# Kernel tuning notes

Measured on AMD Instinct MI355X. Metric: run time of the kernel, lower is better.

## Reference

```python
"""Hybrid diffusion / flow-matching backbone over latent tokens with an un-noised context prefix.

Inputs:  x (BATCH, SEQ, D_MODEL) noisy latent tokens on a GRID_W-wide grid, c (BATCH, D_MODEL) per-sample
         conditioning, ctx (BATCH, CTX_LEN, D_MODEL) context tokens, c_ctx (D_MODEL,) learned context
         conditioning, plus per-layer weights.
Output:  (BATCH, SEQ, D_MODEL) final-RMSNormed latent stream.
Even layers: one combined input projection split into 4 Fourier heads (real part of a 2-D DFT over
(positions, head channels)) and 8-query / 2-kv-head windowed attention (+-128 tokens, per-head sink,
2-D axial rotary on latents, all context keys in the same softmax); outputs concatenated -> one output
projection. Odd layers: multi-scale centred pooling mixer (windows 2/4/8/16 on four channel groups).
Every layer ends with a SwiGLU FFN. All sub-layers use RMSNorm + adaLN shift/scale/gate.
"""
import jax, jax.numpy as jnp
from jax import lax
import numpy as np


D_MODEL = 1024
BATCH = 8
SEQ = 4096
DEPTH = 4

GRID_W = 64
CTX_LEN = 256
EPS = 1e-6

FOURIER_HEADS = 4
FOURIER_HEAD_DIM = D_MODEL // 8
FOURIER_WIDTH = FOURIER_HEADS * FOURIER_HEAD_DIM
HEAD_DIM = 64
N_Q_HEADS = (D_MODEL // 2) // HEAD_DIM
N_KV_HEADS = 2
GQA_GROUP = N_Q_HEADS // N_KV_HEADS
ATTN_WIDTH = N_Q_HEADS * HEAD_DIM
KV_WIDTH = N_KV_HEADS * HEAD_DIM
Q_END = FOURIER_WIDTH + ATTN_WIDTH
IN_WIDTH = Q_END + 2 * KV_WIDTH
MIX_WIDTH = FOURIER_WIDTH + ATTN_WIDTH
WINDOW = 128
BLOCK = 128
ROPE_THETA = 10000.0
POOL_WINDOWS = (2, 4, 8, 16)
POOL_GROUP = D_MODEL // len(POOL_WINDOWS)
FFN_HIDDEN = ((-(-8 * D_MODEL // 3)) + 255) // 256 * 256
N_EVEN = (DEPTH + 1) // 2
N_ODD = DEPTH // 2


def rms_norm(x, g):
    xf = x.astype(jnp.float32)
    y = xf * lax.rsqrt(jnp.mean(xf * xf, axis=-1, keepdims=True) + EPS)
    return (y * g.astype(jnp.float32)).astype(x.dtype)


def ada_mod(cond, w, b):
    m = jax.nn.silu(cond) @ w + b
    return jnp.split(m[..., None, :], 6, axis=-1)


def modulate(h, shift, scale):
    return h * (1 + scale) + shift


def axial_rope_tables(n_tokens):
    rows = n_tokens // GRID_W
    row = jnp.repeat(jnp.arange(rows, dtype=jnp.float32), GRID_W)
    col = jnp.tile(jnp.arange(GRID_W, dtype=jnp.float32), rows)
    n_freq = HEAD_DIM // 4
    inv = ROPE_THETA ** (-jnp.arange(n_freq, dtype=jnp.float32) / n_freq)
    ang = jnp.concatenate([row[:, None] * inv[None], col[:, None] * inv[None]], axis=-1)
    return jnp.cos(ang), jnp.sin(ang)


def apply_rope(x, cos, sin):
    xf = x.astype(jnp.float32).reshape(*x.shape[:-1], HEAD_DIM // 2, 2)
    x1, x2 = xf[..., 0], xf[..., 1]
    c, s = cos[:, None, :], sin[:, None, :]
    out = jnp.stack([x1 * c - x2 * s, x1 * s + x2 * c], axis=-1).reshape(x.shape)
    return out.astype(x.dtype)


def fourier_mix(u):
    B, N, _ = u.shape
    uh = u.astype(jnp.float32).reshape(B, N, FOURIER_HEADS, FOURIER_HEAD_DIM)
    y = jnp.fft.fftn(uh, axes=(1, 3), norm='ortho').real
    return y.reshape(B, N, FOURIER_WIDTH).astype(u.dtype)


def sink_logits(sink, lead_shape):
    s = sink.astype(jnp.float32).reshape(1, N_KV_HEADS, GQA_GROUP, 1, 1)
    return jnp.broadcast_to(s, lead_shape + (1,))


def window_attention(q, k, v, k_ctx, v_ctx, sink):
    B, S = q.shape[:2]
    L = k_ctx.shape[1]
    nb = S // BLOCK
    scale = HEAD_DIM ** -0.5
    pad = ((0, 0), (BLOCK, BLOCK), (0, 0), (0, 0))
    kp, vp = jnp.pad(k, pad), jnp.pad(v, pad)
    qb = q.reshape(B, nb, BLOCK, N_KV_HEADS, GQA_GROUP, HEAD_DIM).transpose(1, 0, 2, 3, 4, 5)

    def one_block(args):
        i, q_i = args
        start = i * BLOCK
        k_i = lax.dynamic_slice_in_dim(kp, start, 3 * BLOCK, axis=1)
        v_i = lax.dynamic_slice_in_dim(vp, start, 3 * BLOCK, axis=1)
        qpos = start + jnp.arange(BLOCK)
        kpos = start - BLOCK + jnp.arange(3 * BLOCK)
        valid = (jnp.abs(kpos[None, :] - qpos[:, None]) <= WINDOW) & (kpos[None, :] >= 0) & (kpos[None, :] < S)
        s_win = jnp.einsum('bqkgd,bjkd->bkgqj', q_i, k_i).astype(jnp.float32) * scale
        s_win = jnp.where(valid[None, None, None], s_win, -jnp.inf)
        s_ctx = jnp.einsum('bqkgd,bckd->bkgqc', q_i, k_ctx).astype(jnp.float32) * scale
        logits = jnp.concatenate([s_win, s_ctx, sink_logits(sink, s_win.shape[:-1])], axis=-1)
        p = jax.nn.softmax(logits, axis=-1)
        p_win = p[..., :3 * BLOCK].astype(v.dtype)
        p_ctx = p[..., 3 * BLOCK:3 * BLOCK + L].astype(v.dtype)
        return (jnp.einsum('bkgqj,bjkd->bqkgd', p_win, v_i)
                + jnp.einsum('bkgqc,bckd->bqkgd', p_ctx, v_ctx))

    o = lax.map(one_block, (jnp.arange(nb), qb))
    return o.transpose(1, 0, 2, 3, 4, 5).reshape(B, S, ATTN_WIDTH)


def context_attention(q_c, k_c, v_c, sink):
    B, L = q_c.shape[:2]
    qg = q_c.reshape(B, L, N_KV_HEADS, GQA_GROUP, HEAD_DIM)
    s = jnp.einsum('bqkgd,bckd->bkgqc', qg, k_c).astype(jnp.float32) * HEAD_DIM ** -0.5
    p = jax.nn.softmax(jnp.concatenate([s, sink_logits(sink, s.shape[:-1])], axis=-1), axis=-1)
    p = p[..., :L].astype(v_c.dtype)
    return jnp.einsum('bkgqc,bckd->bqkgd', p, v_c).reshape(B, L, ATTN_WIDTH)


def even_mixer(xn, xcn, w_in, w_out, sink, cos, sin, with_ctx_out):
    B, S, _ = xn.shape
    L = xcn.shape[1]
    proj = xn @ w_in
    f_in = proj[..., :FOURIER_WIDTH]
    q = proj[..., FOURIER_WIDTH:Q_END].reshape(B, S, N_Q_HEADS, HEAD_DIM)
    k = proj[..., Q_END:Q_END + KV_WIDTH].reshape(B, S, N_KV_HEADS, HEAD_DIM)
    v = proj[..., Q_END + KV_WIDTH:].reshape(B, S, N_KV_HEADS, HEAD_DIM)
    q = apply_rope(q, cos, sin)
    k = apply_rope(k, cos, sin)
    kv_c = xcn @ w_in[:, Q_END:]
    k_c = kv_c[..., :KV_WIDTH].reshape(B, L, N_KV_HEADS, HEAD_DIM)
    v_c = kv_c[..., KV_WIDTH:].reshape(B, L, N_KV_HEADS, HEAD_DIM)
    attn = window_attention(q, k, v, k_c, v_c, sink)
    y = jnp.concatenate([fourier_mix(f_in), attn], axis=-1) @ w_out
    if not with_ctx_out:
        return y, None
    fq_c = xcn @ w_in[:, :Q_END]
    f_c = fq_c[..., :FOURIER_WIDTH]
    q_c = fq_c[..., FOURIER_WIDTH:].reshape(B, L, N_Q_HEADS, HEAD_DIM)
    attn_c = context_attention(q_c, k_c, v_c, sink)
    y_c = jnp.concatenate([fourier_mix(f_c), attn_c], axis=-1) @ w_out
    return y, y_c


def pool_mix(h, w_pool, scale):
    B, N, _ = h.shape
    hf = h.astype(jnp.float32)
    csum = jnp.pad(jnp.cumsum(hf, axis=1), ((0, 0), (1, 0), (0, 0)))
    t = np.arange(N)
    outs = []
    for g, w in enumerate(POOL_WINDOWS):
        lo = np.clip(t - w // 2, 0, N)
        hi = np.clip(t + w // 2, 0, N)
        sl = slice(g * POOL_GROUP, (g + 1) * POOL_GROUP)
        cg = csum[..., sl]
        count = jnp.asarray(hi - lo, dtype=jnp.float32)[None, :, None]
        outs.append((cg[:, hi] - cg[:, lo]) / count - hf[..., sl])
    y = jnp.stack(outs, axis=2).astype(h.dtype)
    y = jnp.einsum('bngc,gcd->bngd', y, w_pool).reshape(B, N, D_MODEL)
    return y * scale


def swiglu(h, w1, w3, w2):
    return (jax.nn.silu(h @ w1) * (h @ w3)) @ w2


def setup_inputs(seed: int = 0) -> dict:
    key = jax.random.key(seed)
    ks = jax.random.split(key, 18)
    f32 = jnp.float32

    def nrm(k, shape, s=1.0):
        return s * jax.random.normal(k, shape, f32)

    return {
        'x': nrm(ks[0], (BATCH, SEQ, D_MODEL)),
        'c': nrm(ks[1], (BATCH, D_MODEL)),
        'ctx': nrm(ks[2], (BATCH, CTX_LEN, D_MODEL)),
        'c_ctx': nrm(ks[3], (D_MODEL,)),
        'ada_w': nrm(ks[4], (DEPTH, D_MODEL, 6 * D_MODEL), 0.5 * D_MODEL ** -0.5),
        'ada_b': nrm(ks[5], (DEPTH, 6 * D_MODEL), 0.02),
        'norm_mix_g': 1.0 + nrm(ks[6], (DEPTH, D_MODEL), 0.05),
        'norm_ffn_g': 1.0 + nrm(ks[7], (DEPTH, D_MODEL), 0.05),
        'mix_in_w': nrm(ks[8], (N_EVEN, D_MODEL, IN_WIDTH), D_MODEL ** -0.5),
        'mix_out_w': nrm(ks[9], (N_EVEN, MIX_WIDTH, D_MODEL), MIX_WIDTH ** -0.5),
        'attn_sink': nrm(ks[10], (N_EVEN, N_Q_HEADS), 0.5),
        'pool_w': nrm(ks[11], (N_ODD, len(POOL_WINDOWS), POOL_GROUP, POOL_GROUP), POOL_GROUP ** -0.5),
        'pool_scale': 1.0 + nrm(ks[12], (N_ODD, D_MODEL), 0.1),
        'ffn_w1': nrm(ks[13], (DEPTH, D_MODEL, FFN_HIDDEN), D_MODEL ** -0.5),
        'ffn_w3': nrm(ks[14], (DEPTH, D_MODEL, FFN_HIDDEN), D_MODEL ** -0.5),
        'ffn_w2': nrm(ks[15], (DEPTH, FFN_HIDDEN, D_MODEL), FFN_HIDDEN ** -0.5),
        'final_g': 1.0 + nrm(ks[16], (D_MODEL,), 0.05),
    }


def reference(x, c, ctx, c_ctx, ada_w, ada_b, norm_mix_g, norm_ffn_g, mix_in_w, mix_out_w,
              attn_sink, pool_w, pool_scale, ffn_w1, ffn_w3, ffn_w2, final_g):
    n_tokens = x.shape[1]
    cos, sin = axial_rope_tables(n_tokens)
    last_ctx_reader = max(range(0, DEPTH, 2))
    h, hc = x, ctx
    for layer in range(DEPTH):
        sh1, sc1, g1, sh2, sc2, g2 = ada_mod(c, ada_w[layer], ada_b[layer])
        update_ctx = layer < last_ctx_reader
        need_ctx_in = update_ctx or (layer % 2 == 0 and layer <= last_ctx_reader)
        if need_ctx_in:
            csh1, csc1, cg1, csh2, csc2, cg2 = ada_mod(c_ctx, ada_w[layer], ada_b[layer])
            xcn = modulate(rms_norm(hc, norm_mix_g[layer]), csh1, csc1)
        xn = modulate(rms_norm(h, norm_mix_g[layer]), sh1, sc1)
        j = layer // 2
        if layer % 2 == 0:
            y, y_c = even_mixer(xn, xcn, mix_in_w[j], mix_out_w[j], attn_sink[j], cos, sin, update_ctx)
        else:
            y = pool_mix(xn, pool_w[j], pool_scale[j])
            y_c = pool_mix(xcn, pool_w[j], pool_scale[j]) if update_ctx else None
        h = h + g1 * y
        hn = modulate(rms_norm(h, norm_ffn_g[layer]), sh2, sc2)
        h = h + g2 * swiglu(hn, ffn_w1[layer], ffn_w3[layer], ffn_w2[layer])
        if update_ctx:
            hc = hc + cg1 * y_c
            hcn = modulate(rms_norm(hc, norm_ffn_g[layer]), csh2, csc2)
            hc = hc + cg2 * swiglu(hcn, ffn_w1[layer], ffn_w3[layer], ffn_w2[layer])
    return rms_norm(h, final_g)
```

## Files before the change

kernel.hip:

```cpp
#include <hip/hip_runtime.h>
#include <hip/hip_cooperative_groups.h>
#include <cstdio>
#include <cstdint>
namespace cg = cooperative_groups;

#define LAS __attribute__((address_space(3)))
typedef unsigned short bf16_t;
typedef short bf16x8 __attribute__((ext_vector_type(8)));
typedef short s16x4 __attribute__((ext_vector_type(4)));
typedef float f32x4 __attribute__((ext_vector_type(4)));
typedef float f32x2 __attribute__((ext_vector_type(2)));
typedef float f32x16 __attribute__((ext_vector_type(16)));
typedef unsigned u32x4 __attribute__((ext_vector_type(4)));
typedef unsigned u32x2 __attribute__((ext_vector_type(2)));

constexpr int D = 1024, NB = 8, SEQ = 4096, NLAT = NB * SEQ, CTX = 256, NCTX = NB * CTX, MALL = NLAT + NCTX, FF = 2816, DEPTH = 4;
constexpr int MODW = 6 * D;
constexpr float EPS = 1e-6f;
constexpr float QSCALE = 0.125f * 1.4426950408889634f;
constexpr float LOG2E = 1.4426950408889634f;

constexpr size_t MiB = 1u << 20;
constexpr size_t WS_MOD = 0, WS_ROPE = 1 * MiB, WS_DFT256 = 2 * MiB, WS_HC = 3 * MiB, WS_HB = 11 * MiB, WS_XN = 75 * MiB;
constexpr size_t WS_W13 = 143 * MiB, WS_W2 = 187 * MiB, WS_WQKV = 209 * MiB, WS_WF = 212 * MiB, WS_WO = 216 * MiB, WS_WP = 220 * MiB;
// ... 9 lines not shown
constexpr int LDS_BYTES = 147456;

__device__ __forceinline__ unsigned cvt_pk_bf16(float lo, float hi) { unsigned r; asm volatile("v_cvt_pk_bf16_f32 %0, %1, %2" : "=v"(r) : "v"(lo), "v"(hi)); return r; }
__device__ __forceinline__ float wave_sum(float v) {
#pragma unroll
    for (int o = 1; o < 64; o <<= 1) v += __shfl_xor(v, o);
    return v;
}
__device__ __forceinline__ int opaque_tid() { int t = threadIdx.x; asm volatile("" : "+v"(t)); return t; }
__device__ __forceinline__ f32x4 ld4(const float* p) { return *(const f32x4*)p; }
__device__ __forceinline__ f32x4 ld4(const bf16_t* p) { const u32x2 w = *(const u32x2*)p; return (f32x4){__uint_as_float(w.x << 16), __uint_as_float(w.x & 0xffff0000u), __uint_as_float(w.y << 16), __uint_as_float(w.y & 0xffff0000u)}; }
__device__ __forceinline__ f32x2 ld2(const float* p) { return *(const f32x2*)p; }
__device__ __forceinline__ f32x2 ld2(const bf16_t* p) { const unsigned w = *(const unsigned*)p; return (f32x2){__uint_as_float(w << 16), __uint_as_float(w & 0xffff0000u)}; }
__device__ __forceinline__ float silu_f(float x) { return x * __builtin_amdgcn_rcpf(1.0f + __expf(-x)); }
__device__ __forceinline__ void silu_mul8(f32x4 a0, f32x4 b0, f32x4 a1, f32x4 b1, f32x4& o0, f32x4& o1) {
    const f32x4 t0 = a0 * (-1.4426950408889634f), t1 = a1 * (-1.4426950408889634f);
    f32x4 e0, e1;
#pragma unroll
    for (int j = 0; j < 4; ++j) { e0[j] = __builtin_amdgcn_exp2f(t0[j]); e1[j] = __builtin_amdgcn_exp2f(t1[j]); }
    const f32x4 d0 = e0 + 1.0f, d1 = e1 + 1.0f;
    f32x4 r0, r1;
#pragma unroll
    for (int j = 0; j < 4; ++j) { r0[j] = __builtin_amdgcn_rcpf(d0[j]); r1[j] = __builtin_amdgcn_rcpf(d1[j]); }
    o0 = (a0 * b0) * r0; o1 = (a1 * b1) * r1;
}

namespace pg8 {
constexpr int BM = 256, BK = 64, HALF = 128, HTB = HALF * BK * 2, STAGE_BYTES = 8 * HTB, WGM = 8;
__device__ __forceinline__ int lds_byte(int r, int c) { const int st = (r >> 4) * 2 + (c >> 5), rr = r & 15, cc = c & 31, ob = rr * 64 + cc * 2; return st * 1024 + (ob ^ (((ob >> 9) & 1) << 5)); }
__device__ __forceinline__ void stage_rc(int b, int& R, int& C) { const int st = b / 1024, sb = b % 1024, swz = sb ^ (((sb >> 9) & 1) << 5); R = (st >> 1) * 16 + swz / 64; C = (st & 1) * 32 + (swz % 64) / 2; }
__device__ __forceinline__ int perm32(int rho) { const int n = rho >> 4, i = rho & 15; return 8 * (i >> 2) + 4 * n + (i & 3); }

struct Unit { int pm, pn, z; };
struct Gemm { const bf16_t* A; const bf16_t* Bt; int K, lda, ldb; long sA, sB; };

struct Order {
    int nN, nZ, per, G, vcu, gsh, zfast; unsigned nig, inv;
    __device__ __forceinline__ Order(int nM_, int nN_, int nZ_, int G_, int vcu_, int gsh_, int zfast_ = 0) {
        nN = nN_; nZ = nZ_; per = nM_ * nN_; G = G_; vcu = vcu_; gsh = gsh_; zfast = zfast_; nig = (unsigned)nN_ << gsh_;
        inv = (unsigned)__builtin_amdgcn_readfirstlane((int)((1u << 24) / nig + 1u));
    }
    __device__ __forceinline__ bool next(int i, Unit& u) const {
        const unsigned L = (unsigned)i * (unsigned)G + (unsigned)vcu;
        if (L >= (unsigned)per * (unsigned)nZ) return false;
        unsigned z, w;
        if (nZ == 1) { z = 0u; w = L; }
        else if (zfast) { z = L % (unsigned)nZ; w = L / (unsigned)nZ; }
        else { z = L / (unsigned)per; w = L - z * (unsigned)per; }
        const unsigned gid = (w * inv) >> 24, r = w - gid * nig;
        u.pm = (int)((gid << gsh) + (r & ((1u << gsh) - 1u))); u.pn = (int)(r >> gsh); u.z = (int)z; return true;
    }
};

template <class Epi>
__device__ __forceinline__ void gemm_phase(LAS unsigned char* lds, const Gemm g, const Order& S, const Epi& E) {
    const int tid = opaque_tid(), wid = __builtin_amdgcn_readfirstlane(tid >> 6), lane = tid & 63, wr = wid >> 2, wc = wid & 3, fr = lane & 15, fq = lane >> 4;
    const int K = g.K, nt = K / BK;
    unsigned voffA[2], voffB[2];
#pragma unroll
    for (int i = 0; i < 2; ++i) { int R, C; stage_rc(tid * 16 + i * 8192, R, C); const int Rb = Epi::PERM ? ((R & ~31) + perm32(R & 31)) : R;
        voffA[i] = (unsigned)(R * g.lda + C) * 2u; voffB[i] = (unsigned)(Rb * g.ldb + C) * 2u; }
    const size_t kstep = (size_t)(BK * 2);
    const size_t hstepA = (size_t)HALF * g.lda * 2, hstepB = (size_t)HALF * g.ldb * 2;
    const size_t tstepA = 2 * hstepA, tstepB = 2 * hstepB;
    const unsigned ldsw = (unsigned)wid * 1024u;
    const int aoff = lds_byte(wr * 64 + fr, fq * 8), boff = lds_byte(wc * 32 + fr, fq * 8);
#define PG8_SA(b, h) (((b) * 2 + (h)) * HTB)
#define PG8_SB(b, h) ((4 + (b) * 2 + (h)) * HTB)
#define PG8_STAGE(bufoff, gbase, voff) do { _Pragma("unroll") for (int _i = 0; _i < 2; ++_i) \
        __builtin_amdgcn_global_load_lds((const unsigned*)((const char*)(gbase) + (voff)[_i]), (LAS unsigned*)(lds + (bufoff) + ldsw + _i * 8192), 16, 0, 0); } while (0)
#define PG8_LDA(dst, b, h) do { _Pragma("unroll") for (int m = 0; m < 4; ++m) _Pragma("unroll") for (int k = 0; k < 2; ++k) dst[m][k] = *(const LAS bf16x8*)(lds + PG8_SA(b, h) + aoff + m * 2048 + k * 1024); } while (0)
#define PG8_LDB(dst, b, h) do { _Pragma("unroll") for (int n = 0; n < 2; ++n) _Pragma("unroll") for (int k = 0; k < 2; ++k) dst[n][k] = *(const LAS bf16x8*)(lds + PG8_SB(b, h) + boff + n * 2048 + k * 1024); } while (0)
#define PG8_MMA(ai, bj, At, Bt) do { __builtin_amdgcn_s_setprio(1); _Pragma("unroll") for (int m = 0; m < 4; ++m) _Pragma("unroll") for (int n = 0; n < 2; ++n) _Pragma("unroll") for (int k = 0; k < 2; ++k) \
        acc[ai][bj][m][n] = __builtin_amdgcn_mfma_f32_16x16x32_bf16(Bt[n][k], At[m][k], acc[ai][bj][m][n], 0, 0, 0); __builtin_amdgcn_s_setprio(0); } while (0)
#define PG8_WAIT_V(n) asm volatile("s_waitcnt vmcnt(" #n ")" ::: "memory")
#define PG8_WAIT_L(n) asm volatile("s_waitcnt lgkmcnt(" #n ")" ::: "memory")
#define PG8_BAR __builtin_amdgcn_s_barrier()
#define PG8_SCHED __builtin_amdgcn_sched_barrier(0)
#define PG8_UA(u) ((const char*)g.A + ((size_t)(u).z * (size_t)g.sA) * 2 + (size_t)(u).pm * tstepA)
#define PG8_UB(u) ((const char*)g.Bt + ((size_t)(u).z * (size_t)g.sB) * 2 + (size_t)(u).pn * tstepB)
    Unit cur, nxt; int ui = 0;
    if (!S.next(0, cur)) return;
    f32x4 acc[2][2][4][2];
#pragma unroll
    for (int a = 0; a < 2; ++a)
#pragma unroll
        for (int b = 0; b < 2; ++b)
#pragma unroll
            for (int m = 0; m < 4; ++m)
#pragma unroll
                for (int n = 0; n < 2; ++n) acc[a][b][m][n] = (f32x4){0.f, 0.f, 0.f, 0.f};
    bf16x8 At[4][2], B0[2][2], B1[2][2];
    const char* cA = PG8_UA(cur); const char* cB = PG8_UB(cur);
    PG8_STAGE(PG8_SB(0, 0), cB, voffB); PG8_STAGE(PG8_SB(0, 1), cB + hstepB, voffB); PG8_STAGE(PG8_SA(0, 0), cA, voffA); PG8_STAGE(PG8_SA(0, 1), cA + hstepA, voffA);
    if (wr == 1) PG8_BAR;
    PG8_WAIT_V(2); PG8_BAR;
    PG8_STAGE(PG8_SB(1, 0), cB + kstep, voffB); PG8_STAGE(PG8_SA(1, 0), cA + kstep, voffA); PG8_STAGE(PG8_SB(1, 1), cB + hstepB + kstep, voffB);
    PG8_WAIT_V(6); PG8_BAR;
    for (;;) {
        const bool has_next = S.next(ui + 1, nxt);
        const char* nA = has_next ? PG8_UA(nxt) : cA; const char* nB = has_next ? PG8_UB(nxt) : cB;
        for (int t = 0; t < nt; t += 2) {
            const bool last = (t == nt - 2);
            const char* a1 = cA + (size_t)(t + 1) * kstep;
            const char* a2 = last ? nA : cA + (size_t)(t + 2) * kstep; const char* b2 = last ? nB : cB + (size_t)(t + 2) * kstep;
            const char* a3 = a2 + kstep; const char* b3 = b2 + kstep;
            PG8_LDB(B0, 0, 0); PG8_LDB(B1, 0, 1); PG8_SCHED; PG8_LDA(At, 0, 0); PG8_STAGE(PG8_SA(1, 1), a1 + hstepA, voffA);
            PG8_WAIT_V(8); PG8_WAIT_L(0); PG8_BAR; PG8_MMA(0, 0, At, B0); PG8_MMA(0, 1, At, B1); PG8_BAR; PG8_SCHED;
            PG8_LDA(At, 0, 1); PG8_STAGE(PG8_SB(0, 0), b2, voffB); PG8_STAGE(PG8_SB(0, 1), b2 + hstepB, voffB); PG8_STAGE(PG8_SA(0, 0), a2, voffA);
            PG8_WAIT_V(8); PG8_WAIT_L(0); PG8_BAR; PG8_MMA(1, 0, At, B0); PG8_MMA(1, 1, At, B1); PG8_BAR; PG8_SCHED;
            PG8_LDB(B0, 1, 0); PG8_LDB(B1, 1, 1); PG8_SCHED; PG8_LDA(At, 1, 0); PG8_STAGE(PG8_SA(0, 1), a2 + hstepA, voffA);
            PG8_WAIT_V(8); PG8_WAIT_L(0); PG8_BAR; PG8_MMA(0, 0, At, B0); PG8_MMA(0, 1, At, B1); PG8_BAR; PG8_SCHED;
            PG8_LDA(At, 1, 1); PG8_STAGE(PG8_SB(1, 0), b3, voffB); PG8_STAGE(PG8_SB(1, 1), b3 + hstepB, voffB); PG8_STAGE(PG8_SA(1, 0), a3, voffA);
            PG8_WAIT_V(8); PG8_WAIT_L(0); PG8_BAR; PG8_MMA(1, 0, At, B0); PG8_MMA(1, 1, At, B1); PG8_BAR; PG8_SCHED;
        }
        if (wr == 0) PG8_BAR;
        E(acc, cur, wr, wc, fr, fq);
        if (!has_next) break;
#pragma unroll
        for (int a = 0; a < 2; ++a)
#pragma unroll
            for (int b = 0; b < 2; ++b)
#pragma unroll
                for (int m = 0; m < 4; ++m)
#pragma unroll
                    for (int n = 0; n < 2; ++n) acc[a][b][m][n] = (f32x4){0.f, 0.f, 0.f, 0.f};
        cur = nxt; cA = nA; cB = nB; ++ui;
        if (wr == 1) PG8_BAR;
    }
    PG8_WAIT_V(0);
    PG8_BAR;
#undef PG8_SA
#undef PG8_SB
#undef PG8_STAGE
#undef PG8_LDA
#undef PG8_LDB
#undef PG8_MMA
#undef PG8_WAIT_V
#undef PG8_WAIT_L
#undef PG8_BAR
#undef PG8_SCHED
#undef PG8_UA
#undef PG8_UB
}

typedef const f32x4 (&AccRef)[2][2][4][2];

// ... 92 lines not shown
    static constexpr bool PERM = true;
    const TB* baseL; const TB* baseC; bf16_t* outL; bf16_t* outC; const float* gate;
    int zcol;
    static __device__ __forceinline__ void ld8(const float* p, f32x4& a, f32x4& b) { a = *(const f32x4*)p; b = *(const f32x4*)(p + 4); }
    static __device__ __forceinline__ void ld8(const bf16_t* p, f32x4& a, f32x4& b) { const u32x4 w = *(const u32x4*)p;
        a = (f32x4){__uint_as_float(w.x << 16), __uint_as_float(w.x & 0xffff0000u), __uint_as_float(w.y << 16), __uint_as_float(w.y & 0xffff0000u)};
        b = (f32x4){__uint_as_float(w.z << 16), __uint_as_float(w.z & 0xffff0000u), __uint_as_float(w.w << 16), __uint_as_float(w.w & 0xffff0000u)}; }
    __device__ __forceinline__ void operator()(AccRef acc, const Unit& u, int wr, int wc, int fr_, int fq_) const {
        int fr = fr_, fq = fq_; asm volatile("" : "+v"(fr), "+v"(fq));
        const int r0 = u.pm * BM; const TB* bs; bf16_t* os; int mb;
        if (r0 < NLAT) { bs = baseL + (size_t)r0 * D; os = outL + (size_t)r0 * D; mb = r0 >> 12; }
        else { bs = baseC + (size_t)(r0 - NLAT) * D; os = outC + (size_t)(r0 - NLAT) * D; mb = 8; }
        const int col0 = u.z * zcol + u.pn * BM + wc * 32 + 8 * fq;
        f32x4 gv[2][2];
#pragma unroll
        for (int bj = 0; bj < 2; ++bj)
#pragma unroll
            for (int n = 0; n < 2; ++n) gv[bj][n] = *(const f32x4*)(gate + (size_t)mb * MODW + col0 + bj * HALF + 4 * n);
#pragma unroll
        for (int ai = 0; ai < 2; ++ai) {
            f32x4 b4[4][2][2];
#pragma unroll
            for (int mm = 0; mm < 4; ++mm) { const unsigned off = (unsigned)((ai * HALF + wr * 64 + mm * 16 + fr) * D + col0);
#pragma unroll
                for (int bj = 0; bj < 2; ++bj) ld8(bs + off + bj * HALF, b4[mm][bj][0], b4[mm][bj][1]); }
            asm volatile("" ::: "memory");
#pragma unroll
            for (int mm = 0; mm < 4; ++mm) { const unsigned off = (unsigned)((ai * HALF + wr * 64 + mm * 16 + fr) * D + col0);
#pragma unroll
                for (int bj = 0; bj < 2; ++bj) { const f32x4 o0 = b4[mm][bj][0] + gv[bj][0] * acc[ai][bj][mm][0], o1 = b4[mm][bj][1] + gv[bj][1] * acc[ai][bj][mm][1];
                    u32x4 w; w.x = cvt_pk_bf16(o0[0], o0[1]); w.y = cvt_pk_bf16(o0[2], o0[3]); w.z = cvt_pk_bf16(o1[0], o1[1]); w.w = cvt_pk_bf16(o1[2], o1[3]);
                    *(u32x4*)(os + off + bj * HALF) = w; } }
            asm volatile("" ::: "memory"); }
    }
};
struct EpiPartial {
    static constexpr bool PERM = false;
    float* S; long zoff;
    __device__ __forceinline__ void operator()(AccRef acc, const Unit& u, int wr, int wc, int fr, int fq) const {
        float* os = S + (size_t)u.z * zoff + (size_t)(u.pm * BM) * D + u.pn * BM + wc * 32 + 4 * fq;
#pragma unroll
        for (int ai = 0; ai < 2; ++ai)
#pragma unroll
            for (int m = 0; m < 4; ++m) { const size_t off = (size_t)(ai * HALF + wr * 64 + m * 16 + fr) * D;
#pragma unroll
                for (int bj = 0; bj < 2; ++bj)
#pragma unroll
                    for (int n = 0; n < 2; ++n) *(f32x4*)(os + off + bj * HALF + n * 16) = acc[ai][bj][m][n]; }
    }
};
}

namespace att {
constexpr int KSTR = 144, VSTR = 264;
constexpr int KBUF = 128 * KSTR, VBUF = 64 * VSTR, BUF = KBUF + VBUF;
struct Args { const bf16_t* Q; const bf16_t* Kb; bf16_t* MIX; const float* sink; };
__device__ __forceinline__ int crow(int r, int hi) { return (r & 3) + 8 * (r >> 2) + 4 * hi; }

__device__ __forceinline__ void unit(LAS unsigned char* lds, const Args& A, int b, int blk, int kvh) {
    const int tid = opaque_tid(), lane = tid & 63, r32 = lane & 31, hi = lane >> 5, wid = __builtin_amdgcn_readfirstlane(tid >> 6);
    const bool cq = blk >= 32;
    const int hq = kvh * 4 + (wid >> 1);
    const int qloc = (wid & 1) * 64;
    const size_t qrow0 = cq ? (size_t)NLAT + b * CTX + (blk - 32) * 128 : (size_t)b * SEQ + blk * 128;
    bf16x8 qf[2][4];
#pragma unroll
// ... 182 lines not shown
        } else {
            XB_SPIN(xb_ld(&bar[XB_XGEN(b.x)]) == gen, bar);
            __builtin_amdgcn_fence(__ATOMIC_ACQUIRE, "agent");
            asm volatile("s_waitcnt vmcnt(0)" ::: "memory");
        }
    }
    __syncthreads();
}

struct Params {
    const float *x, *c, *ctx, *c_ctx, *ada_w, *ada_b, *norm_mix_g, *norm_ffn_g, *mix_in_w, *mix_out_w, *attn_sink, *pool_w, *pool_scale, *ffn_w1, *ffn_w3, *ffn_w2, *final_g;
    float* out; unsigned char* ws;
};

__device__ __forceinline__ void tr_item(const float* W, int spitch, int ncols, bf16_t* WT, int dpitch, int mode, int roff, const float* nscale, LAS float* scr, int item, int lane) {
    const int nblk = ncols / 32, kb = item / nblk, nb = item % nblk, k0 = 64 * kb, n0 = 32 * nb;
    float tv[32];
#pragma unroll
    for (int i = 0; i < 32; ++i) tv[i] = W[(size_t)(k0 + 2 * i + (lane >> 5)) * spitch + n0 + (lane & 31)];
#pragma unroll
    for (int i = 0; i < 32; ++i) scr[(2 * i + (lane >> 5)) * 33 + (lane & 31)] = tv[i];
    asm volatile("s_waitcnt lgkmcnt(0)" ::: "memory");
    const int c = lane & 7;
#pragma unroll
    for (int j = 0; j < 4; ++j) { const int n = (lane >> 3) + 8 * j; const LAS float* s = scr + (8 * c) * 33 + n;
        const float sc = nscale ? nscale[n0 + n] : 1.0f;
        const int gn = n0 + n; const int drow = (mode == 0) ? (roff + gn) : ((gn >> 7) * 256 + (gn & 127) + roff);
        u32x4 o; o.x = cvt_pk_bf16(s[0 * 33] * sc, s[1 * 33] * sc); o.y = cvt_pk_bf16(s[2 * 33] * sc, s[3 * 33] * sc); o.z = cvt_pk_bf16(s[4 * 33] * sc, s[5 * 33] * sc); o.w = cvt_pk_bf16(s[6 * 33] * sc, s[7 * 33] * sc);
        *(u32x4*)(WT + (size_t)drow * dpitch + k0 + 8 * c) = o; }
    asm volatile("s_waitcnt lgkmcnt(0)" ::: "memory");
}

template <class TS>
__device__ __forceinline__ void norm_load(f32x4 (&v)[4][4], const TS* srcL, const TS* srcC, int row0, int lane) {
    const TS* src = (row0 < NLAT) ? srcL + (size_t)row0 * D : srcC + (size_t)(row0 - NLAT) * D;
#pragma unroll
    for (int r = 0; r < 4; ++r)
#pragma unroll
        for (int j = 0; j < 4; ++j) v[r][j] = ld4(src + (size_t)r * D + lane * 4 + 256 * j);
}
template <class TS>
__device__ __forceinline__ void norm_pass(const TS* srcL, const TS* srcC, const float* gvec, const float* modl, int shift_off, int scale_off, bf16_t* XN, int M, int gw, int NGW) {
    const int lane = opaque_tid() & 63;
    int row0 = gw * 4;
    if (row0 >= M) return;
    f32x4 v[4][4], vn[4][4];
    norm_load(v, srcL, srcC, row0, lane);
    for (;;) {
        const int rown = row0 + NGW * 4; const bool has_next = rown < M;
        if (has_next) norm_load(vn, srcL, srcC, rown, lane);
        const int mb = (row0 < NLAT) ? (row0 >> 12) : 8;
        float rstd[4];
#pragma unroll
        for (int r = 0; r < 4; ++r) { float ss = 0.f;
#pragma unroll
            for (int j = 0; j < 4; ++j) ss += (v[r][j].x * v[r][j].x + v[r][j].y * v[r][j].y) + (v[r][j].z * v[r][j].z + v[r][j].w * v[r][j].w);
            rstd[r] = rsqrtf(wave_sum(ss) * (1.0f / D) + EPS); }
        const float* mrow = modl + (size_t)mb * MODW;
#pragma unroll
        for (int j = 0; j < 4; ++j) { const int c = lane * 4 + 256 * j;
            const f32x4 g4 = *(const f32x4*)(gvec + c), sc4 = *(const f32x4*)(mrow + scale_off + c), sh4 = *(const f32x4*)(mrow + shift_off + c);
            const f32x4 G4 = g4 * (sc4 + 1.0f);
#pragma unroll
            for (int r = 0; r < 4; ++r) { const f32x4 q = v[r][j] * rstd[r] * G4 + sh4;
                u32x2 w; w.x = cvt_pk_bf16(q.x, q.y); w.y = cvt_pk_bf16(q.z, q.w);
                ((u32x2*)(XN + (size_t)(row0 + r) * D) + lane)[64 * j] = w; } }
        if (!has_next) break;
#pragma unroll
        for (int r = 0; r < 4; ++r)
#pragma unroll
            for (int j = 0; j < 4; ++j) v[r][j] = vn[r][j];
        row0 = rown;
    }
}

template <int HALF>
__device__ __forceinline__ void pool_rows(const f32x2 (&v)[47], f32x2 G2, int t0, int N, bf16_t* po) {
    f32x2 S = (f32x2){0.f, 0.f};
#pragma unroll
    for (int i = 8 - HALF; i < 8 + HALF; ++i) S += v[i];
#pragma unroll
    for (int t = 0; t < 32; ++t) {
        const int tt = t0 + t;
        const int lo = (tt - HALF) > 0 ? (tt - HALF) : 0, hh = (tt + HALF) < N ? (tt + HALF) : N;
        const float icnt = 1.0f / (float)(hh - lo);
        const f32x2 r = G2 * (S * icnt - v[t + 8]);
        *(unsigned*)(po + (size_t)t * D) = cvt_pk_bf16(r.x, r.y);
        if (t < 31) S += v[t + 8 + HALF] - v[t + 8 - HALF];
    }
}
struct PoolItem { int t0, N, mb; const bf16_t* base; size_t orow0; };
__device__ __forceinline__ PoolItem pool_item(int item, const bf16_t* srcL, const bf16_t* srcC) {
    PoolItem q;
    if (item < 1024) { const int seq = item >> 7; q.t0 = (item & 127) * 32; q.N = SEQ; q.base = srcL + (size_t)seq * SEQ * D; q.mb = seq; q.orow0 = (size_t)seq * SEQ; }
    else { const int it = item - 1024; const int seq = it >> 3; q.t0 = (it & 7) * 32; q.N = CTX; q.base = srcC + (size_t)seq * CTX * D; q.mb = 8; q.orow0 = (size_t)NLAT + seq * CTX; }
    return q;
}
__device__ __forceinline__ void pool_load(f32x2 (&v)[47], const PoolItem& q, int c0) {
    const bf16_t* colp = q.base + c0;
#pragma unroll
    for (int i = 0; i < 47; ++i) { const int t = q.t0 - 8 + i; v[i] = (t >= 0 && t < q.N) ? ld2(colp + (size_t)t * D) : (f32x2){0.f, 0.f}; }
}
__device__ __forceinline__ void pool_pass(const bf16_t* srcL, const bf16_t* srcC, const float* gvec, const float* modl, int scale_off, bf16_t* PO, bool with_ctx, LAS float* lds_f, int G) {
    const int tid = opaque_tid(), lane = tid & 63, wave = tid >> 6;
    LAS float* part = lds_f;
// ... 9 lines not shown
    f32x2 v[47], vn[47];
    PoolItem cur = pool_item(i0, srcL, srcC);
    pool_load(v, cur, c0);
    for (int item = i0; item < i1; ++item) {
        PoolItem nxt = cur;
        const bool has_next = item + 1 < i1;
        if (has_next) { nxt = pool_item(item + 1, srcL, srcC); pool_load(vn, nxt, c0); }
#pragma unroll
        for (int i = 0; i < 47; ++i) { const float s = wave_sum(v[i].x * v[i].x + v[i].y * v[i].y); if (lane == 0) part[wave * 48 + i] = s; }
        __syncthreads();
        if (tid < 47) { float s = 0.f;
#pragma unroll
            for (int w = 0; w < 8; ++w) s += part[w * 48 + tid];
            srs[tid] = rsqrtf(s * (1.0f / D) + EPS); }
        __syncthreads();
#pragma unroll
        for (int i = 0; i < 47; ++i) v[i] = v[i] * srs[i];
        const f32x2 sc2 = *(const f32x2*)(modl + (size_t)cur.mb * MODW + scale_off + c0);
        const f32x2 G2 = g2 * (sc2 + 1.0f);
        bf16_t* po = PO + (cur.orow0 + cur.t0) * D + c0;
        if (grp == 0) pool_rows<1>(v, G2, cur.t0, cur.N, po);
        else if (grp == 1) pool_rows<2>(v, G2, cur.t0, cur.N, po);
        else if (grp == 2) pool_rows<4>(v, G2, cur.t0, cur.N, po);
        else pool_rows<8>(v, G2, cur.t0, cur.N, po);
        __syncthreads();
        if (has_next) {
#pragma unroll
            for (int i = 0; i < 47; ++i) v[i] = vn[i];
            cur = nxt; }
    }
}

__device__ __forceinline__ float bf2f(unsigned short h) { return __uint_as_float((unsigned)h << 16); }
__device__ __forceinline__ void fold_pass(const bf16_t* FT, bf16_t* FTF, int gw, int NGW) {
    const int lane = opaque_tid() & 63;
    for (int r = gw; r < 4096; r += NGW) {
        const bf16_t* a = FT + (size_t)r * 8192; bf16_t* o = FTF + (size_t)r * 4096;
        bf16x8 lo[2][4], mi[2][4]; unsigned short m0[2][4];
        const unsigned short a2048 = a[2048];
#pragma unroll
        for (int part = 0; part < 2; ++part)
#pragma unroll
            for (int j = 0; j < 4; ++j) { const bf16_t* s = a + part * 4096; const int n0 = 8 * (lane + 64 * j);
                lo[part][j] = *(const bf16x8*)(s + n0);
                mi[part][j] = *(const bf16x8*)(s + 4096 - n0 - 8);
                m0[part][j] = s[(n0 > 0) ? (4096 - n0) : 0]; }
        asm volatile("" ::: "memory");
#pragma unroll
        for (int part = 0; part < 2; ++part) { const float sg = part ? -1.0f : 1.0f;
#pragma unroll
            for (int j = 0; j < 4; ++j) { const int n0 = 8 * (lane + 64 * j);
                float v[8];
                v[0] = bf2f((unsigned short)lo[part][j][0]) + sg * bf2f(m0[part][j]);
#pragma unroll
                for (int e = 1; e < 8; ++e) v[e] = bf2f((unsigned short)lo[part][j][e]) + sg * bf2f((unsigned short)mi[part][j][8 - e]);
                if (n0 == 0) v[0] = part ? bf2f(a2048) : bf2f((unsigned short)lo[part][j][0]);
                u32x4 w; w.x = cvt_pk_bf16(v[0], v[1]); w.y = cvt_pk_bf16(v[2], v[3]); w.z = cvt_pk_bf16(v[4], v[5]); w.w = cvt_pk_bf16(v[6], v[7]);
                *(u32x4*)(o + part * 2048 + n0) = w; } }
    }
}

__device__ __forceinline__ void ffn_weights_convert(const Params& p, bf16_t* W13, bf16_t* W2, int l_lo, int l_hi, int widx, int nw, LAS float* scr) {
    const int lane = opaque_tid() & 63;
    constexpr int I_W = 16 * 88, I_2 = 44 * 32, I_L = 2 * I_W + I_2;
    const int n = (l_hi - l_lo) * I_L;
    for (int it = widx; it < n; it += nw) {
        const int l = l_lo + it / I_L; const int r = it % I_L;
        if (r < I_W) tr_item(p.ffn_w1 + (size_t)l * D * FF, FF, FF, W13 + (size_t)l * W13_L, D, 1, 0, nullptr, scr, r, lane);
        else if (r < 2 * I_W) tr_item(p.ffn_w3 + (size_t)l * D * FF, FF, FF, W13 + (size_t)l * W13_L, D, 1, 128, nullptr, scr, r - I_W, lane);
        else tr_item(p.ffn_w2 + (size_t)l * FF * D, D, D, W2 + (size_t)l * W2_L, FF, 0, 0, nullptr, scr, r - 2 * I_W, lane);
    }
}

__global__ void __launch_bounds__(512, 2) fwd_kernel(Params p) {
    extern __shared__ __attribute__((aligned(16))) unsigned char lds_raw[];
    LAS unsigned char* lds = (LAS unsigned char*)lds_raw;
    cg::grid_group grid = cg::this_grid();
    const int tid = threadIdx.x, lane = tid & 63, wave = __builtin_amdgcn_readfirstlane(tid >> 6);
    const int G = gridDim.x, bx = blockIdx.x;
    const int vcu = (G % 8 == 0) ? (bx % 8) * (G / 8) + bx / 8 : bx;
    const int gw = vcu * 8 + wave, NGW = G * 8;
    const int gtid = bx * 512 + tid, NT = G * 512;
    unsigned char* ws = p.ws;
    volatile LAS unsigned* bst = (volatile LAS unsigned*)(lds + 131072 + 1024);
    if (tid < 2) bst[tid] = 0u;
    __syncthreads();
    XcdBarrier xbar = xcd_barrier_post((unsigned*)(ws + WS_BAR), bst);
    float* MOD = (float*)(ws + WS_MOD); float* ROPE = (float*)(ws + WS_ROPE); bf16_t* DFT256 = (bf16_t*)(ws + WS_DFT256); bf16_t* HC = (bf16_t*)(ws + WS_HC); bf16_t* HB = (bf16_t*)(ws + WS_HB);
    bf16_t* DFT = (bf16_t*)(ws + WS_DFT); bf16_t* XN = (bf16_t*)(ws + WS_XN);
    bf16_t* W13 = (bf16_t*)(ws + WS_W13); bf16_t* W2 = (bf16_t*)(ws + WS_W2); bf16_t* WQKV = (bf16_t*)(ws + WS_WQKV); bf16_t* WF = (bf16_t*)(ws + WS_WF); bf16_t* WO = (bf16_t*)(ws + WS_WO); bf16_t* WP = (bf16_t*)(ws + WS_WP);
    bf16_t* U = (bf16_t*)(ws + WS_U); bf16_t* Qb = (bf16_t*)(ws + WS_Q); bf16_t* Kb = (bf16_t*)(ws + WS_K);
    bf16_t* FTF = (bf16_t*)(ws + WS_FTF); bf16_t* FT = (bf16_t*)(ws + WS_FT); bf16_t* FTc = (bf16_t*)(ws + WS_FTC); bf16_t* MIX = (bf16_t*)(ws + WS_MIX);

    {
        LAS float* sS = (LAS float*)lds;
        LAS float* sR = (LAS float*)(lds + 9 * 1024 * 4);
        for (int idx = tid; idx < 9 * 1024; idx += 512) { const int r = idx >> 10, k = idx & 1023; const float v = r < 8 ? p.c[r * 1024 + k] : p.c_ctx[k]; sS[idx] = v / (1.0f + __expf(-v)); }
        __syncthreads();
        for (int item = bx; item < 4 * 96; item += G) {
            const int layer = item / 96, j0 = (item % 96) * 64;
            const float* W = p.ada_w + (size_t)layer * D * MODW + j0 + lane;
            float a0 = 0.f, a1 = 0.f, a2 = 0.f, a3 = 0.f, a4 = 0.f, a5 = 0.f, a6 = 0.f, a7 = 0.f, a8 = 0.f;
#pragma unroll 1
            for (int kb = 0; kb < 128; kb += 32) {
                float wv[32];
#pragma unroll
                for (int e = 0; e < 32; ++e) wv[e] = W[(size_t)(wave * 128 + kb + e) * MODW];
#pragma unroll
                for (int e = 0; e < 32; ++e) { const int k = wave * 128 + kb + e;
                    a0 += sS[k] * wv[e]; a1 += sS[1024 + k] * wv[e]; a2 += sS[2048 + k] * wv[e]; a3 += sS[3072 + k] * wv[e]; a4 += sS[4096 + k] * wv[e];
                    a5 += sS[5120 + k] * wv[e]; a6 += sS[6144 + k] * wv[e]; a7 += sS[7168 + k] * wv[e]; a8 += sS[8192 + k] * wv[e]; } }
            LAS float* rr = sR + wave * 9 * 64 + lane;
            rr[0] = a0; rr[64] = a1; rr[128] = a2; rr[192] = a3; rr[256] = a4; rr[320] = a5; rr[384] = a6; rr[448] = a7; rr[512] = a8;
            __syncthreads();
            for (int o = tid; o < 576; o += 512) { const int r = o >> 6, l = o & 63; float s = 0.f;
#pragma unroll
                for (int w = 0; w < 8; ++w) s += sR[(w * 9 + r) * 64 + l];
                MOD[((size_t)layer * 9 + r) * MODW + j0 + l] = s + p.ada_b[(size_t)layer * MODW + j0 + l]; }
            __syncthreads();
        }
        {
            LAS float* wt = (LAS float*)lds;
            LAS float* tc = (LAS float*)(lds + 32 * 129 * 4);
            for (int item = bx; item < 256; item += G) {
// ... 49 lines not shown
        for (int idx = gtid; idx < 256 * 64; idx += NT) {
            const int k = idx >> 6, n0 = (idx & 63) * 8; const bool sp = n0 >= 256; const int nn = n0 & 255;
            float v[8];
#pragma unroll
            for (int e = 0; e < 8; ++e) { const float t = (float)((k * (nn + e)) & 255) * (1.0f / 256.0f); v[e] = (sp ? -__builtin_amdgcn_sinf(t) : __builtin_amdgcn_cosf(t)) * (1.0f / 16.0f); }
            u32x4 o; o.x = cvt_pk_bf16(v[0], v[1]); o.y = cvt_pk_bf16(v[2], v[3]); o.z = cvt_pk_bf16(v[4], v[5]); o.w = cvt_pk_bf16(v[6], v[7]);
            *(u32x4*)(DFT256 + (size_t)k * 512 + n0) = o;
        }
        for (int idx = gtid; idx < 64 * 16; idx += NT) {
            const int pos = idx >> 4, f = idx & 15;
            const float inv = exp2f(-(float)f * (13.287712379549449f / 16.0f));
            const float turns = (float)pos * inv * 0.15915494309189535f;
            const float fr = turns - floorf(turns);
            ROPE[2 * idx] = __builtin_amdgcn_cosf(fr); ROPE[2 * idx + 1] = __builtin_amdgcn_sinf(fr);
        }
    }
    grid.sync();

    for (int layer = 0; layer < DEPTH; ++layer) {
        const float* modl = MOD + (size_t)layer * 9 * MODW;
        const int jj = layer >> 1;
        const bool upd_ctx = layer < 2;
        if ((layer & 1) == 0) {
            const int Mrows = MALL;
            if (layer == 0) norm_pass(p.x, p.ctx, p.norm_mix_g + (size_t)layer * D, modl, 0, D, XN, Mrows, gw, NGW);
            else norm_pass(HB, HC, p.norm_mix_g + (size_t)layer * D, modl, 0, D, XN, Mrows, gw, NGW);
            xcd_barrier(xbar);
            { pg8::Gemm g{XN, WQKV + (size_t)jj * WQKV_L, D, D, D, 0, 0}; pg8::Order S(Mrows / 256, 3, 1, G, vcu, 3);
              pg8::EpiQKV E{Qb, Kb, ROPE}; pg8::gemm_phase(lds, g, S, E); }
            { const int ntok = upd_ctx ? MALL : NLAT;
              pg8::Gemm g{WF + (size_t)jj * WF_L, XN, D, D, D, 0, 0}; pg8::Order S(4, ntok / 256, 1, G, G - 1 - vcu, 2);
              pg8::EpiFT E{FT, FTc}; pg8::gemm_phase(lds, g, S, E); }
            xcd_barrier(xbar);
            if (upd_ctx && G > 32) { if (vcu >= 32) fold_pass(FT, FTF, (vcu - 32) * 8 + wave, (G - 32) * 8); }
            else fold_pass(FT, FTF, gw, NGW);
            { att::Args A{Qb, Kb, MIX, p.attn_sink + jj * 8};
              const int nun = 512 + (upd_ctx ? 32 : 0);
              for (int un = vcu; un < nun; un += G) {
                  int b, blk, kvh;
                  if (un < 512) { b = un >> 6; blk = (un >> 1) & 31; kvh = un & 1; } else { const int q = un - 512; b = q >> 2; blk = 32 + ((q >> 1) & 1); kvh = q & 1; }
                  att::unit(lds, A, b, blk, kvh);
              } }
            xcd_barrier(xbar);
            { pg8::Gemm g{DFT, FTF, 4096, 4096, 4096, 0, (long)512 * 4096}; pg8::Order S(16, 2, 8, G, vcu, 3);
              pg8::EpiStore E{MIX, 1024, (long)SEQ * 1024}; pg8::gemm_phase(lds, g, S, E); }
            if (upd_ctx) { pg8::Gemm g{DFT256, FTc, 512, 512, 512, 0, (long)512 * 512}; pg8::Order S(1, 2, 8, G, vcu, 0);
              pg8::EpiStore E{MIX + (size_t)NLAT * 1024, 1024, (long)CTX * 1024}; pg8::gemm_phase(lds, g, S, E); }
            xcd_barrier(xbar);
            { const int Mo = upd_ctx ? MALL : NLAT;
              pg8::Gemm g{MIX, WO + (size_t)jj * WO_L, D, D, D, 0, 0}; pg8::Order S(Mo / 256, 4, 1, G, vcu, 3);
              if (layer == 0) { pg8::EpiResH<float> E{p.x, p.ctx, HB, HC, modl + 2 * D, 0}; pg8::gemm_phase(lds, g, S, E); }
              else { pg8::EpiResH<bf16_t> E{HB, HC, HB, HC, modl + 2 * D, 0}; pg8::gemm_phase(lds, g, S, E); } }
            xcd_barrier(xbar);
        } else {
            pool_pass(HB, HC, p.norm_mix_g + (size_t)layer * D, modl, D, MIX, upd_ctx, (LAS float*)lds, G);
            xcd_barrier(xbar);
            { const int Mo = upd_ctx ? MALL : NLAT;
              pg8::Gemm g{MIX, WP + (size_t)jj * WP_L, 256, D, 256, 256, 65536}; pg8::Order S(Mo / 256, 1, 4, G, vcu, 3, 1);
              pg8::EpiResH<bf16_t> E{HB, HC, HB, HC, modl + 2 * D, 256}; pg8::gemm_phase(lds, g, S, E); }
            xcd_barrier(xbar);
        }
        const int Mf = upd_ctx ? MALL : NLAT;
        norm_pass(HB, HC, p.norm_ffn_g + (size_t)layer * D, modl, 3 * D, 4 * D, XN, Mf, gw, NGW);
        xcd_barrier(xbar);
        { pg8::Gemm g{XN, W13 + (size_t)layer * W13_L, D, D, D, 0, 0}; pg8::Order S(Mf / 256, 22, 1, G, vcu, 3);
          pg8::EpiSwiGLU E{U}; pg8::gemm_phase(lds, g, S, E); }
        xcd_barrier(xbar);
        { pg8::Gemm g{U, W2 + (size_t)layer * W2_L, FF, FF, FF, 0, 0}; pg8::Order S(NLAT / 256, 4, 1, G, vcu, 3);
          pg8::EpiResH<bf16_t> E{HB, HC, HB, HC, modl + 5 * D, 0}; pg8::gemm_phase(lds, g, S, E); }
        if (upd_ctx) {
            float* SL = (float*)(ws + WS_SLAB);
            { pg8::Gemm g{U + (size_t)NLAT * FF, W2 + (size_t)layer * W2_L, FF / 2, FF, FF, FF / 2, FF / 2}; pg8::Order S(NCTX / 256, 4, 2, G, vcu, 3);
              pg8::EpiPartial E{SL, (long)NCTX * D}; pg8::gemm_phase(lds, g, S, E); }
            { const int cb = (G > 64) ? 64 : 0;
              if (vcu >= cb) ffn_weights_convert(p, W13, W2, layer == 0 ? 1 : 2, layer == 0 ? 2 : 4, (vcu - cb) * 8 + wave, (G - cb) * 8, (LAS float*)(lds + wave * 8448)); }
            xcd_barrier(xbar);
            { const int lane_c = opaque_tid() & 63; const float* g2 = modl + (size_t)8 * MODW + 5 * D;
              for (int row = gw; row < NCTX; row += NGW) {
// ... 56 lines not shown
```

Measured before the change: 3.642 ms.

## Exploit DFT row symmetry to halve the sequence-axis Fourier GEMM

The 4096-point sequence DFT GEMM now uses only half the K range (2048) with split cos/sin halves and a diagonal-only MMA mode. A new epilogue writes outputs for both k and SEQ-k, using the symmetry of the real DFT. The fold pass also computes the Nyquist term and an alternating-sum correction so the k=2048 row and the symmetric fix-up are available. Separately, the norm pass drops its register double-buffered prefetch in favour of a simple loop. The main change is meant to cut DFT FLOPs roughly in half, at the risk of subtle numerical or indexing errors.

```diff
diff --git a/kernel.hip b/kernel.hip
--- a/kernel.hip
+++ b/kernel.hip
@@ -65,7 +65,7 @@
 __device__ __forceinline__ int perm32(int rho) { const int n = rho >> 4, i = rho & 15; return 8 * (i >> 2) + 4 * n + (i & 3); }
 
 struct Unit { int pm, pn, z; };
-struct Gemm { const bf16_t* A; const bf16_t* Bt; int K, lda, ldb; long sA, sB; };
+struct Gemm { const bf16_t* A; const bf16_t* Bt; int K, lda, ldb; long sA, sB; long hsA = 0, hsB = 0, tsA = 0, tsB = 0; };
 
 struct Order {
     int nN, nZ, per, G, vcu, gsh, zfast; unsigned nig, inv;
@@ -85,7 +85,7 @@
     }
 };
 
-template <class Epi>
+template <class Epi, bool DIAG = false>
 __device__ __forceinline__ void gemm_phase(LAS unsigned char* lds, const Gemm g, const Order& S, const Epi& E) {
     const int tid = opaque_tid(), wid = __builtin_amdgcn_readfirstlane(tid >> 6), lane = tid & 63, wr = wid >> 2, wc = wid & 3, fr = lane & 15, fq = lane >> 4;
     const int K = g.K, nt = K / BK;
@@ -94,8 +94,8 @@
     for (int i = 0; i < 2; ++i) { int R, C; stage_rc(tid * 16 + i * 8192, R, C); const int Rb = Epi::PERM ? ((R & ~31) + perm32(R & 31)) : R;
         voffA[i] = (unsigned)(R * g.lda + C) * 2u; voffB[i] = (unsigned)(Rb * g.ldb + C) * 2u; }
     const size_t kstep = (size_t)(BK * 2);
-    const size_t hstepA = (size_t)HALF * g.lda * 2, hstepB = (size_t)HALF * g.ldb * 2;
-    const size_t tstepA = 2 * hstepA, tstepB = 2 * hstepB;
+    const size_t hstepA = g.hsA ? (size_t)g.hsA : (size_t)HALF * g.lda * 2, hstepB = g.hsB ? (size_t)g.hsB : (size_t)HALF * g.ldb * 2;
+    const size_t tstepA = g.tsA ? (size_t)g.tsA : 2 * hstepA, tstepB = g.tsB ? (size_t)g.tsB : 2 * hstepB;
     const unsigned ldsw = (unsigned)wid * 1024u;
     const int aoff = lds_byte(wr * 64 + fr, fq * 8), boff = lds_byte(wc * 32 + fr, fq * 8);
 #define PG8_SA(b, h) (((b) * 2 + (h)) * HTB)
@@ -139,13 +139,13 @@
             const char* a2 = last ? nA : cA + (size_t)(t + 2) * kstep; const char* b2 = last ? nB : cB + (size_t)(t + 2) * kstep;
             const char* a3 = a2 + kstep; const char* b3 = b2 + kstep;
             PG8_LDB(B0, 0, 0); PG8_LDB(B1, 0, 1); PG8_SCHED; PG8_LDA(At, 0, 0); PG8_STAGE(PG8_SA(1, 1), a1 + hstepA, voffA);
-            PG8_WAIT_V(8); PG8_WAIT_L(0); PG8_BAR; PG8_MMA(0, 0, At, B0); PG8_MMA(0, 1, At, B1); PG8_BAR; PG8_SCHED;
+            PG8_WAIT_V(8); PG8_WAIT_L(0); PG8_BAR; PG8_MMA(0, 0, At, B0); if (!DIAG) PG8_MMA(0, 1, At, B1); PG8_BAR; PG8_SCHED;
             PG8_LDA(At, 0, 1); PG8_STAGE(PG8_SB(0, 0), b2, voffB); PG8_STAGE(PG8_SB(0, 1), b2 + hstepB, voffB); PG8_STAGE(PG8_SA(0, 0), a2, voffA);
-            PG8_WAIT_V(8); PG8_WAIT_L(0); PG8_BAR; PG8_MMA(1, 0, At, B0); PG8_MMA(1, 1, At, B1); PG8_BAR; PG8_SCHED;
+            PG8_WAIT_V(8); PG8_WAIT_L(0); PG8_BAR; if (!DIAG) PG8_MMA(1, 0, At, B0); PG8_MMA(1, 1, At, B1); PG8_BAR; PG8_SCHED;
             PG8_LDB(B0, 1, 0); PG8_LDB(B1, 1, 1); PG8_SCHED; PG8_LDA(At, 1, 0); PG8_STAGE(PG8_SA(0, 1), a2 + hstepA, voffA);
-            PG8_WAIT_V(8); PG8_WAIT_L(0); PG8_BAR; PG8_MMA(0, 0, At, B0); PG8_MMA(0, 1, At, B1); PG8_BAR; PG8_SCHED;
+            PG8_WAIT_V(8); PG8_WAIT_L(0); PG8_BAR; PG8_MMA(0, 0, At, B0); if (!DIAG) PG8_MMA(0, 1, At, B1); PG8_BAR; PG8_SCHED;
             PG8_LDA(At, 1, 1); PG8_STAGE(PG8_SB(1, 0), b3, voffB); PG8_STAGE(PG8_SB(1, 1), b3 + hstepB, voffB); PG8_STAGE(PG8_SA(1, 0), a3, voffA);
-            PG8_WAIT_V(8); PG8_WAIT_L(0); PG8_BAR; PG8_MMA(1, 0, At, B0); PG8_MMA(1, 1, At, B1); PG8_BAR; PG8_SCHED;
+            PG8_WAIT_V(8); PG8_WAIT_L(0); PG8_BAR; if (!DIAG) PG8_MMA(1, 0, At, B0); PG8_MMA(1, 1, At, B1); PG8_BAR; PG8_SCHED;
         }
         if (wr == 0) PG8_BAR;
         E(acc, cur, wr, wc, fr, fq);
@@ -304,6 +304,26 @@
                     u32x4 w; w.x = cvt_pk_bf16(o0[0], o0[1]); w.y = cvt_pk_bf16(o0[2], o0[3]); w.z = cvt_pk_bf16(o1[0], o1[1]); w.w = cvt_pk_bf16(o1[2], o1[3]);
                     *(u32x4*)(os + off + bj * HALF) = w; } }
             asm volatile("" ::: "memory"); }
+    }
+};
+struct EpiDftSym {
+    static constexpr bool PERM = true;
+    bf16_t* MIXp; const float* a2048;
+    __device__ __forceinline__ void operator()(AccRef acc, const Unit& u, int wr, int wc, int fr_, int fq_) const {
+        int fr = fr_, fq = fq_; asm volatile("" : "+v"(fr), "+v"(fq));
+        const int c0 = u.pn * HALF + wc * 32 + 8 * fq;
+        const f32x4 t0 = *(const f32x4*)(a2048 + u.z * 512 + c0), t1 = *(const f32x4*)(a2048 + u.z * 512 + c0 + 4);
+        const float sg2 = (fr & 1) ? -2.0f : 2.0f;
+        bf16_t* base = MIXp + (size_t)u.z * SEQ * 1024 + c0;
+#pragma unroll
+        for (int m = 0; m < 4; ++m) { const int k = u.pm * HALF + wr * 64 + m * 16 + fr;
+            const f32x4 u10 = acc[0][0][m][0], u11 = acc[0][0][m][1], u20 = acc[1][1][m][0], u21 = acc[1][1][m][1];
+            const f32x4 y0 = u10 + u20, y1 = u11 + u21;
+            u32x4 w; w.x = cvt_pk_bf16(y0[0], y0[1]); w.y = cvt_pk_bf16(y0[2], y0[3]); w.z = cvt_pk_bf16(y1[0], y1[1]); w.w = cvt_pk_bf16(y1[2], y1[3]);
+            *(u32x4*)(base + (size_t)k * 1024) = w;
+            if (k > 0) { const f32x4 z0 = u10 - u20 + t0 * sg2, z1 = u11 - u21 + t1 * sg2;
+                u32x4 v; v.x = cvt_pk_bf16(z0[0], z0[1]); v.y = cvt_pk_bf16(z0[2], z0[3]); v.z = cvt_pk_bf16(z1[0], z1[1]); v.w = cvt_pk_bf16(z1[2], z1[3]);
+                *(u32x4*)(base + (size_t)(SEQ - k) * 1024) = v; } }
     }
 };
 struct EpiPartial {
@@ -552,24 +572,16 @@
 }
 
 template <class TS>
-__device__ __forceinline__ void norm_load(f32x4 (&v)[4][4], const TS* srcL, const TS* srcC, int row0, int lane) {
-    const TS* src = (row0 < NLAT) ? srcL + (size_t)row0 * D : srcC + (size_t)(row0 - NLAT) * D;
-#pragma unroll
-    for (int r = 0; r < 4; ++r)
-#pragma unroll
-        for (int j = 0; j < 4; ++j) v[r][j] = ld4(src + (size_t)r * D + lane * 4 + 256 * j);
-}
-template <class TS>
 __device__ __forceinline__ void norm_pass(const TS* srcL, const TS* srcC, const float* gvec, const float* modl, int shift_off, int scale_off, bf16_t* XN, int M, int gw, int NGW) {
     const int lane = opaque_tid() & 63;
-    int row0 = gw * 4;
-    if (row0 >= M) return;
-    f32x4 v[4][4], vn[4][4];
-    norm_load(v, srcL, srcC, row0, lane);
-    for (;;) {
-        const int rown = row0 + NGW * 4; const bool has_next = rown < M;
-        if (has_next) norm_load(vn, srcL, srcC, rown, lane);
-        const int mb = (row0 < NLAT) ? (row0 >> 12) : 8;
+    for (int row0 = gw * 4; row0 < M; row0 += NGW * 4) {
+        const TS* src; int mb;
+        if (row0 < NLAT) { src = srcL + (size_t)row0 * D; mb = row0 >> 12; } else { src = srcC + (size_t)(row0 - NLAT) * D; mb = 8; }
+        f32x4 v[4][4];
+#pragma unroll
+        for (int r = 0; r < 4; ++r)
+#pragma unroll
+            for (int j = 0; j < 4; ++j) v[r][j] = ld4(src + (size_t)r * D + lane * 4 + 256 * j);
         float rstd[4];
 #pragma unroll
         for (int r = 0; r < 4; ++r) { float ss = 0.f;
@@ -585,12 +597,6 @@
             for (int r = 0; r < 4; ++r) { const f32x4 q = v[r][j] * rstd[r] * G4 + sh4;
                 u32x2 w; w.x = cvt_pk_bf16(q.x, q.y); w.y = cvt_pk_bf16(q.z, q.w);
                 ((u32x2*)(XN + (size_t)(row0 + r) * D) + lane)[64 * j] = w; } }
-        if (!has_next) break;
-#pragma unroll
-        for (int r = 0; r < 4; ++r)
-#pragma unroll
-            for (int j = 0; j < 4; ++j) v[r][j] = vn[r][j];
-        row0 = rown;
     }
 }
 
@@ -666,7 +672,7 @@
 }
 
 __device__ __forceinline__ float bf2f(unsigned short h) { return __uint_as_float((unsigned)h << 16); }
-__device__ __forceinline__ void fold_pass(const bf16_t* FT, bf16_t* FTF, int gw, int NGW) {
+__device__ __forceinline__ void fold_pass(const bf16_t* FT, bf16_t* FTF, float* A2048, bf16_t* MIXp, int gw, int NGW) {
     const int lane = opaque_tid() & 63;
     for (int r = gw; r < 4096; r += NGW) {
         const bf16_t* a = FT + (size_t)r * 8192; bf16_t* o = FTF + (size_t)r * 4096;
@@ -680,6 +686,7 @@
                 mi[part][j] = *(const bf16x8*)(s + 4096 - n0 - 8);
                 m0[part][j] = s[(n0 > 0) ? (4096 - n0) : 0]; }
         asm volatile("" ::: "memory");
+        float alt = 0.f;
 #pragma unroll
         for (int part = 0; part < 2; ++part) { const float sg = part ? -1.0f : 1.0f;
 #pragma unroll
@@ -689,8 +696,12 @@
 #pragma unroll
                 for (int e = 1; e < 8; ++e) v[e] = bf2f((unsigned short)lo[part][j][e]) + sg * bf2f((unsigned short)mi[part][j][8 - e]);
                 if (n0 == 0) v[0] = part ? bf2f(a2048) : bf2f((unsigned short)lo[part][j][0]);
+                if (part == 0) alt += ((v[0] - v[1]) + (v[2] - v[3])) + ((v[4] - v[5]) + (v[6] - v[7]));
                 u32x4 w; w.x = cvt_pk_bf16(v[0], v[1]); w.y = cvt_pk_bf16(v[2], v[3]); w.z = cvt_pk_bf16(v[4], v[5]); w.w = cvt_pk_bf16(v[6], v[7]);
                 *(u32x4*)(o + part * 2048 + n0) = w; } }
+        alt = wave_sum(alt);
+        if (lane == 0) { const float a2 = bf2f(a2048) * (1.0f / 64.0f); A2048[r] = a2;
+            MIXp[((size_t)(r >> 9) * SEQ + 2048) * 1024 + (r & 511)] = (bf16_t)(cvt_pk_bf16(alt * (1.0f / 64.0f) + a2, 0.f) & 0xffffu); }
     }
 }
 
@@ -724,6 +735,7 @@
     bf16_t* DFT = (bf16_t*)(ws + WS_DFT); bf16_t* XN = (bf16_t*)(ws + WS_XN);
     bf16_t* W13 = (bf16_t*)(ws + WS_W13); bf16_t* W2 = (bf16_t*)(ws + WS_W2); bf16_t* WQKV = (bf16_t*)(ws + WS_WQKV); bf16_t* WF = (bf16_t*)(ws + WS_WF); bf16_t* WO = (bf16_t*)(ws + WS_WO); bf16_t* WP = (bf16_t*)(ws + WS_WP);
     bf16_t* U = (bf16_t*)(ws + WS_U); bf16_t* Qb = (bf16_t*)(ws + WS_Q); bf16_t* Kb = (bf16_t*)(ws + WS_K);
+    float* A2048 = (float*)(ws + WS_DFT256 + 512 * 1024);
     bf16_t* FTF = (bf16_t*)(ws + WS_FTF); bf16_t* FT = (bf16_t*)(ws + WS_FT); bf16_t* FTc = (bf16_t*)(ws + WS_FTC); bf16_t* MIX = (bf16_t*)(ws + WS_MIX);
 
     {
@@ -839,8 +851,8 @@
               pg8::Gemm g{WF + (size_t)jj * WF_L, XN, D, D, D, 0, 0}; pg8::Order S(4, ntok / 256, 1, G, G - 1 - vcu, 2);
               pg8::EpiFT E{FT, FTc}; pg8::gemm_phase(lds, g, S, E); }
             xcd_barrier(xbar);
-            if (upd_ctx && G > 32) { if (vcu >= 32) fold_pass(FT, FTF, (vcu - 32) * 8 + wave, (G - 32) * 8); }
-            else fold_pass(FT, FTF, gw, NGW);
+            if (upd_ctx && G > 32) { if (vcu >= 32) fold_pass(FT, FTF, A2048, MIX, (vcu - 32) * 8 + wave, (G - 32) * 8); }
+            else fold_pass(FT, FTF, A2048, MIX, gw, NGW);
             { att::Args A{Qb, Kb, MIX, p.attn_sink + jj * 8};
               const int nun = 512 + (upd_ctx ? 32 : 0);
               for (int un = vcu; un < nun; un += G) {
@@ -849,8 +861,9 @@
                   att::unit(lds, A, b, blk, kvh);
               } }
             xcd_barrier(xbar);
-            { pg8::Gemm g{DFT, FTF, 4096, 4096, 4096, 0, (long)512 * 4096}; pg8::Order S(16, 2, 8, G, vcu, 3);
-              pg8::EpiStore E{MIX, 1024, (long)SEQ * 1024}; pg8::gemm_phase(lds, g, S, E); }
+            { pg8::Gemm g{DFT, FTF, 2048, 4096, 4096, 0, (long)512 * 4096, 4096, 4096, (long)128 * 4096 * 2, (long)128 * 4096 * 2};
+              pg8::Order S(16, 4, 8, G, vcu, 3);
+              pg8::EpiDftSym E{MIX, A2048}; pg8::gemm_phase<pg8::EpiDftSym, true>(lds, g, S, E); }
             if (upd_ctx) { pg8::Gemm g{DFT256, FTc, 512, 512, 512, 0, (long)512 * 512}; pg8::Order S(1, 2, 8, G, vcu, 0);
               pg8::EpiStore E{MIX + (size_t)NLAT * 1024, 1024, (long)CTX * 1024}; pg8::gemm_phase(lds, g, S, E); }
             xcd_barrier(xbar);
```

Measured after the change: 3.572 ms (median of 2 runs). About the same (-1.9%).
